# Kernel tuning notes

Measured on AMD Instinct MI355X. Metric: run time of the kernel, lower is better.

## Reference

```python
"""One inference step (1 layer) of a hybrid decoder: parallel-branch mixer layer with
(A) sliding-window grouped-query attention with learned per-head sinks (NoPE, banded blocks)
and (B) gated linear attention (GLA, low-rank data-dependent key-wise decay, chunked exact
per-token recurrence). Each branch has a Mamba-style SiLU gate path, a projection to D_MODEL,
a per-channel sigmoid merge gate, then one shared output projection. Pre-RMSNorm with
adaLN shift/scale/gate from a per-sequence conditioning vector; final RMSNorm.

Inputs:
  x_prompt (BATCH, SEQ, D_MODEL), x_sample (DEC_BATCH, DEC_SEQ, D_MODEL)
  cache_k_win, cache_v_win (DEPTH, DEC_BATCH, min(WINDOW, PAST_LEN), N_KV, HEAD_DIM)
  state_gla (DEPTH, DEC_BATCH, N_HEADS_B, DK_B, DV_B)
  c_prompt (BATCH, D_MODEL), c_sample (DEC_BATCH, D_MODEL), then weights.
Returns tuple:
  y_prompt (BATCH, SEQ, D_MODEL), y_sample (DEC_BATCH, DEC_SEQ, D_MODEL),
  k_win_prompt, v_win_prompt (DEPTH, BATCH, WINDOW, N_KV, HEAD_DIM)   last WINDOW k/v rows,
  gla_state_prompt (DEPTH, BATCH, N_HEADS_B, DK_B, DV_B)              final GLA state,
  k_win_sample, v_win_sample (DEPTH, DEC_BATCH, WINDOW, N_KV, HEAD_DIM) rolled window buffer,
  gla_state_sample (DEPTH, DEC_BATCH, N_HEADS_B, DK_B, DV_B)          updated GLA state.
"""
import jax, jax.numpy as jnp
from jax import lax
import numpy as np

D_MODEL = 4096
BATCH = 2
SEQ = 4096
DEPTH = 1
DEC_BATCH = 128
DEC_SEQ = 8
PAST_LEN = 8192

WIDTH_A = D_MODEL // 2
HEAD_DIM = 64
N_HEADS_A = WIDTH_A // HEAD_DIM
N_KV = N_HEADS_A // 8
GROUP = N_HEADS_A // N_KV
WINDOW = 128
ATTN_BLOCK = 128
WIDTH_B = D_MODEL // 2
N_HEADS_B = 4
DV_B = WIDTH_B // N_HEADS_B
KEY_B = WIDTH_B // 2
DK_B = KEY_B // N_HEADS_B
GATE_RANK = 16
GLA_TAU = 16.0
GLA_CHUNK = 64
EPS = 1e-6
NEG_INF = -1e30
PROJ_SIZES = (WIDTH_A, N_KV * HEAD_DIM, N_KV * HEAD_DIM, WIDTH_A, KEY_B, KEY_B, WIDTH_B, WIDTH_B, GATE_RANK, D_MODEL, D_MODEL)
PROJ_DIM = sum(PROJ_SIZES)


F32 = jnp.float32


def rms_norm(x, g):
    xf = x.astype(F32)
    y = xf * lax.rsqrt(jnp.mean(xf * xf, axis=-1, keepdims=True) + EPS)
    return (y * g.astype(F32)).astype(x.dtype)


def split_columns(p):
    idx = np.cumsum(PROJ_SIZES)[:-1].tolist()
    return jnp.split(p, idx, axis=-1)


def mixer_input(x, c, w_ada, b_ada, norm_gain, w_in):
    mod = jax.nn.silu(c) @ w_ada + b_ada
    shift, scale, gate = jnp.split(mod, 3, axis=-1)
    h = rms_norm(x, norm_gain) * (1 + scale[:, None, :]) + shift[:, None, :]
    return split_columns(h @ w_in), gate


def branch_tensors(parts, w_alpha2, b_alpha):
    qa, ka, va, za, qb, kb, vb, zb, r, ga, gb = parts
    N, L = qa.shape[:2]
    qa = qa.reshape(N, L, N_KV, GROUP, HEAD_DIM)
    ka = ka.reshape(N, L, N_KV, HEAD_DIM)
    va = va.reshape(N, L, N_KV, HEAD_DIM)
    qb = qb.reshape(N, L, N_HEADS_B, DK_B)
    kb = kb.reshape(N, L, N_HEADS_B, DK_B)
    vb = vb.reshape(N, L, N_HEADS_B, DV_B)
    log_a = (jax.nn.log_sigmoid((r @ w_alpha2 + b_alpha).astype(F32)) / GLA_TAU).reshape(N, L, N_HEADS_B, DK_B)
    return qa, ka, va, za, qb, kb, vb, zb, log_a, ga, gb


def window_mask(qpos, kpos):
    d = qpos[..., :, None] - kpos[..., None, :]
    return (d >= 0) & (d <= WINDOW) & (kpos[..., None, :] >= 0)


def sink_softmax(scores, mask, sink):
    s = jnp.where(mask, scores, NEG_INF)
    sink_col = jnp.broadcast_to(sink.astype(F32).reshape(N_KV, GROUP, 1, 1), s.shape[:-1] + (1,))
    p = jax.nn.softmax(jnp.concatenate([s, sink_col], axis=-1), axis=-1)
    return p[..., :-1]


def swa_prompt(q, k, v, sink):
    B, L = q.shape[:2]
    nb = L // ATTN_BLOCK
    qb = q.reshape(B, nb, ATTN_BLOCK, N_KV, GROUP, HEAD_DIM)

    def band(t):
        tb = t.reshape(B, nb, ATTN_BLOCK, N_KV, HEAD_DIM)
        prev = jnp.concatenate([jnp.zeros_like(tb[:, :1]), tb[:, :-1]], axis=1)
        return jnp.concatenate([prev, tb], axis=2)

    kb, vb = band(k), band(v)
    start = jnp.arange(nb)[:, None] * ATTN_BLOCK
    qpos = start + jnp.arange(ATTN_BLOCK)
    kpos = start - ATTN_BLOCK + jnp.arange(2 * ATTN_BLOCK)
    mask = window_mask(qpos, kpos)[None, :, None, None]
    scores = jnp.einsum('bnqhgd,bnkhd->bnhgqk', qb, kb, preferred_element_type=F32) * (HEAD_DIM ** -0.5)
    p = sink_softmax(scores, mask, sink).astype(v.dtype)
    o = jnp.einsum('bnhgqk,bnkhd->bnqhgd', p, vb)
    w = min(WINDOW, L)
    return o.reshape(B, L, WIDTH_A), k[:, -w:], v[:, -w:]


def swa_sample(q, k, v, k_cache, v_cache, sink):
    N, T = q.shape[:2]
    w = k_cache.shape[1]
    k_all = jnp.concatenate([k_cache.astype(k.dtype), k], axis=1)
    v_all = jnp.concatenate([v_cache.astype(v.dtype), v], axis=1)
    qpos = PAST_LEN + jnp.arange(T)
    kpos = PAST_LEN - w + jnp.arange(w + T)
    mask = window_mask(qpos, kpos)
    scores = jnp.einsum('bqhgd,bkhd->bhgqk', q, k_all, preferred_element_type=F32) * (HEAD_DIM ** -0.5)
    p = sink_softmax(scores, mask, sink).astype(v.dtype)
    o = jnp.einsum('bhgqk,bkhd->bqhgd', p, v_all)
    return o.reshape(N, T, WIDTH_A), k_all[:, -w:], v_all[:, -w:]


def gla_recurrent(q, k, v, log_a, s0, chunk):
    N, L = q.shape[:2]
    n = L // chunk

    def blocks(t):
        return jnp.moveaxis(t.astype(F32).reshape((N, n, chunk) + t.shape[2:]), 1, 0)

    qc, kc, vc, ac = blocks(q), blocks(k), blocks(v), blocks(log_a)
    causal = jnp.tril(jnp.ones((chunk, chunk), dtype=bool))

    def step(S, inp):
        qn, kn, vn, an = inp
        b = jnp.cumsum(an, axis=1)
        b_last = b[:, -1]
        q_t = qn * jnp.exp(b) * (DK_B ** -0.5)
        k_t = kn * jnp.exp(-b)
        k_d = kn * jnp.exp(b_last[:, None] - b)
        att = jnp.where(causal, jnp.einsum('nthd,nshd->nhts', q_t, k_t), 0.0)
        o = jnp.einsum('nhts,nshv->nthv', att, vn) + jnp.einsum('nthd,nhdv->nthv', q_t, S)
        S = jnp.exp(b_last)[..., None] * S + jnp.einsum('nshd,nshv->nhdv', k_d, vn)
        return S, o

    S, o = lax.scan(step, s0.astype(F32), (qc, kc, vc, ac))
    o = jnp.moveaxis(o, 0, 1).reshape(N, L, N_HEADS_B, DV_B)
    return o, S


def mixer_output(x, gate, o_a, za, o_b, zb, ga, gb, gla_gain, w_pa, w_pb, w_o):
    N, L = x.shape[:2]
    u_a = (o_a * jax.nn.silu(za)) @ w_pa
    on = o_b * lax.rsqrt(jnp.mean(o_b * o_b, axis=-1, keepdims=True) + EPS) * gla_gain.astype(F32).reshape(N_HEADS_B, DV_B)
    u_b = (on.reshape(N, L, WIDTH_B).astype(x.dtype) * jax.nn.silu(zb)) @ w_pb
    merged = jax.nn.sigmoid(ga) * u_a + jax.nn.sigmoid(gb) * u_b
    return x + gate[:, None, :] * (merged @ w_o)


def setup_inputs(seed: int = 0) -> dict:
    key = jax.random.key(seed)
    ks = jax.random.split(key, 20)
    w_buf = min(WINDOW, PAST_LEN)
    nrm = jax.random.normal
    return {
        "x_prompt": nrm(ks[0], (BATCH, SEQ, D_MODEL), F32),
        "x_sample": nrm(ks[1], (DEC_BATCH, DEC_SEQ, D_MODEL), F32),
        "cache_k_win": nrm(ks[2], (DEPTH, DEC_BATCH, w_buf, N_KV, HEAD_DIM), F32),
        "cache_v_win": nrm(ks[3], (DEPTH, DEC_BATCH, w_buf, N_KV, HEAD_DIM), F32),
        "state_gla": nrm(ks[4], (DEPTH, DEC_BATCH, N_HEADS_B, DK_B, DV_B), F32),
        "c_prompt": nrm(ks[5], (BATCH, D_MODEL), F32),
        "c_sample": nrm(ks[6], (DEC_BATCH, D_MODEL), F32),
        "w_ada": nrm(ks[7], (DEPTH, D_MODEL, 3 * D_MODEL), F32) * (0.5 * D_MODEL ** -0.5),
        "b_ada": nrm(ks[8], (DEPTH, 3 * D_MODEL), F32) * 0.01,
        "norm_gain": 1.0 + 0.01 * nrm(ks[9], (DEPTH, D_MODEL), F32),
        "w_in": nrm(ks[10], (DEPTH, D_MODEL, PROJ_DIM), F32) * (D_MODEL ** -0.5),
        "attn_sink": nrm(ks[11], (DEPTH, N_HEADS_A), F32),
        "w_alpha2": nrm(ks[12], (DEPTH, GATE_RANK, KEY_B), F32) * (GATE_RANK ** -0.5),
        "b_alpha": nrm(ks[13], (DEPTH, KEY_B), F32) * 0.1,
        "gla_norm_gain": 1.0 + 0.01 * nrm(ks[14], (DEPTH, WIDTH_B), F32),
        "w_proj_a": nrm(ks[15], (DEPTH, WIDTH_A, D_MODEL), F32) * (WIDTH_A ** -0.5),
        "w_proj_b": nrm(ks[16], (DEPTH, WIDTH_B, D_MODEL), F32) * (WIDTH_B ** -0.5),
        "w_out": nrm(ks[17], (DEPTH, D_MODEL, D_MODEL), F32) * (D_MODEL ** -0.5),
        "final_norm_gain": 1.0 + 0.01 * nrm(ks[18], (D_MODEL,), F32),
    }


def reference(x_prompt, x_sample, cache_k_win, cache_v_win, state_gla, c_prompt, c_sample,
              w_ada, b_ada, norm_gain, w_in, attn_sink, w_alpha2, b_alpha, gla_norm_gain,
              w_proj_a, w_proj_b, w_out, final_norm_gain):
    xp, xs = x_prompt, x_sample
    kp_l, vp_l, sp_l, ks_l, vs_l, ss_l = [], [], [], [], [], []
    for l in range(DEPTH):
        parts, gate = mixer_input(xp, c_prompt, w_ada[l], b_ada[l], norm_gain[l], w_in[l])
        qa, ka, va, za, qb, kb, vb, zb, log_a, ga, gb = branch_tensors(parts, w_alpha2[l], b_alpha[l])
        o_a, k_win, v_win = swa_prompt(qa, ka, va, attn_sink[l])
        s0 = jnp.zeros((xp.shape[0], N_HEADS_B, DK_B, DV_B), F32)
        o_b, s_fin = gla_recurrent(qb, kb, vb, log_a, s0, GLA_CHUNK)
        xp = mixer_output(xp, gate, o_a, za, o_b, zb, ga, gb, gla_norm_gain[l], w_proj_a[l], w_proj_b[l], w_out[l])
        kp_l.append(k_win)
        vp_l.append(v_win)
        sp_l.append(s_fin.astype(x_prompt.dtype))
        parts, gate = mixer_input(xs, c_sample, w_ada[l], b_ada[l], norm_gain[l], w_in[l])
        qa, ka, va, za, qb, kb, vb, zb, log_a, ga, gb = branch_tensors(parts, w_alpha2[l], b_alpha[l])
        o_a, k_win, v_win = swa_sample(qa, ka, va, cache_k_win[l], cache_v_win[l], attn_sink[l])
        o_b, s_fin = gla_recurrent(qb, kb, vb, log_a, state_gla[l], xs.shape[1])
        xs = mixer_output(xs, gate, o_a, za, o_b, zb, ga, gb, gla_norm_gain[l], w_proj_a[l], w_proj_b[l], w_out[l])
        ks_l.append(k_win)
        vs_l.append(v_win)
        ss_l.append(s_fin.astype(state_gla.dtype))
    y_prompt = rms_norm(xp, final_norm_gain)
    y_sample = rms_norm(xs, final_norm_gain)
    k_win_prompt = jnp.stack(kp_l, axis=0)
    v_win_prompt = jnp.stack(vp_l, axis=0)
    gla_state_prompt = jnp.stack(sp_l, axis=0)
    k_win_sample = jnp.stack(ks_l, axis=0)
    v_win_sample = jnp.stack(vs_l, axis=0)
    gla_state_sample = jnp.stack(ss_l, axis=0)
    return (y_prompt, y_sample, k_win_prompt, v_win_prompt, gla_state_prompt, k_win_sample, v_win_sample, gla_state_sample)
```

## Files before the change

kernel.hip:

```cpp
#include <hip/hip_runtime.h>
#include <cstdio>
#include <cstdint>

#ifndef MK_N_LAUNCHES
#define MK_N_LAUNCHES 1
#endif

#define GAS __attribute__((address_space(1)))
#define LAS __attribute__((address_space(3)))
typedef unsigned short bf16;
typedef unsigned v4u __attribute__((ext_vector_type(4)));
typedef unsigned v2u __attribute__((ext_vector_type(2)));
typedef float f32x2 __attribute__((ext_vector_type(2)));
typedef float f32x4 __attribute__((ext_vector_type(4)));
typedef float f32x16 __attribute__((ext_vector_type(16)));
typedef short bf16x8 __attribute__((ext_vector_type(8)));
typedef __bf16 bf16x2_t __attribute__((ext_vector_type(2)));
#define LDS_WAIT() asm volatile("s_waitcnt lgkmcnt(0)" ::: "memory")
#define VM_WAIT() asm volatile("s_waitcnt vmcnt(0)" ::: "memory")

__device__ __forceinline__ unsigned pk2(float lo, float hi) { f32x2 v = {lo, hi}; bf16x2_t b = __builtin_convertvector(v, bf16x2_t); return __builtin_bit_cast(unsigned, b); }
__device__ __forceinline__ bf16 f2bf(float f) { return (bf16)(pk2(f, 0.f) & 0xffffu); }
__device__ __forceinline__ float bf2f(bf16 b) { return __uint_as_float(((unsigned)b) << 16); }
__device__ __forceinline__ float bflo(unsigned w) { return __uint_as_float(w << 16); }
// ... 301 lines not shown
        else              { boff = WS_ZB;  ldc = 2048; ct = pn - 34; act = 1; }
        bf16* base = (bf16*)(ws + boff);
        const int col0 = ct * 256 + wc * 32 + 8 * fq;
#pragma unroll
        for (int ai = 0; ai < 2; ++ai)
#pragma unroll
            for (int m = 0; m < 4; ++m) { bf16* rowp = base + (size_t)(row0 + ai * 128 + m * 16) * ldc + col0;
#pragma unroll
                for (int bj = 0; bj < 2; ++bj) { f32x4 v0 = acc[ai][bj][m][0], v1 = acc[ai][bj][m][1];
                    if (act != 0) {
#pragma unroll
                        for (int j = 0; j < 4; ++j) { v0[j] *= sigmoidf_(v0[j]); v1[j] *= sigmoidf_(v1[j]); }
                    }
                    v4u w; w.x = pk2(v0[0], v0[1]); w.y = pk2(v0[2], v0[3]); w.z = pk2(v1[0], v1[1]); w.w = pk2(v1[2], v1[3]);
                    __builtin_nontemporal_store(w, (v4u*)(rowp + bj * 128)); } }
    }
};
struct EpiMerge {
    static constexpr bool PERM = true, HAS_MID = true; static constexpr int MT = 3, AUXB = 0;
    const bf16* sga; const bf16* sgb; bf16* out;
    __device__ __forceinline__ void mid(f32x4 (&acc)[2][2][MT][2], const pg8::Unit& u, int wr, int wc, int fr, int fq) const {
        int row0 = u.pm * (64 * MT) + wr * (16 * MT) + fr, col0 = u.pn * 256 + wc * 32 + 8 * fq;
        asm volatile("" : "+v"(row0), "+v"(col0));
#pragma unroll
        for (int ai = 0; ai < 2; ++ai)
#pragma unroll
            for (int m = 0; m < MT; ++m) { const size_t off = (size_t)(row0 + ai * (32 * MT) + m * 16) * DM + col0;
#pragma unroll
                for (int bj = 0; bj < 2; ++bj) { const v4u a = *(const v4u*)(sga + off + bj * 128);
                    const f32x4 r0 = {bflo(a.x), bfhi(a.x), bflo(a.y), bfhi(a.y)}, r1 = {bflo(a.z), bfhi(a.z), bflo(a.w), bfhi(a.w)};
                    acc[ai][bj][m][0] *= r0; acc[ai][bj][m][1] *= r1;
                    asm volatile("" ::: "memory"); } }
    }
    __device__ __forceinline__ void operator()(const f32x4 (&acc)[2][2][MT][2], const pg8::Unit& u, int wr, int wc, int fr, int fq) const {
        const int row0 = u.pm * (64 * MT) + wr * (16 * MT) + fr, col0 = u.pn * 256 + wc * 32 + 8 * fq;
#pragma unroll
        for (int ai = 0; ai < 2; ++ai)
#pragma unroll
            for (int m = 0; m < MT; ++m) { const size_t off = (size_t)(row0 + ai * (32 * MT) + m * 16) * DM + col0;
#pragma unroll
                for (int bj = 0; bj < 2; ++bj) { const v4u b = *(const v4u*)(sgb + off + bj * 128);
                    const f32x4 v0 = acc[ai][bj][m][0], v1 = acc[ai][bj][m][1];
                    v4u w; w.x = pk2(v0[0] * bflo(b.x), v0[1] * bfhi(b.x)); w.y = pk2(v0[2] * bflo(b.y), v0[3] * bfhi(b.y));
                    w.z = pk2(v1[0] * bflo(b.z), v1[1] * bfhi(b.z)); w.w = pk2(v1[2] * bflo(b.w), v1[3] * bfhi(b.w));
                    *(v4u*)(out + off + bj * 128) = w; } }
    }
};
struct EpiOut {
    static constexpr bool PERM = false, HAS_MID = false; static constexpr int MT = 3, AUXB = 0;
    const float* xp; const float* xs; const float* mod; bf16* y; float* ssq;
    __device__ __forceinline__ void operator()(const f32x4 (&acc)[2][2][MT][2], const pg8::Unit& u, int wr, int wc, int fr, int fq) const {
        const int col0 = u.pn * 256 + wc * 32 + 4 * fq;
#pragma unroll
        for (int ai = 0; ai < 2; ++ai)
#pragma unroll
            for (int m = 0; m < MT; ++m) { const int row = u.pm * (64 * MT) + ai * (32 * MT) + wr * (16 * MT) + m * 16 + fr;
                const float* xr = (row < NPR) ? xp + (size_t)row * DM : xs + (size_t)(row - NPR) * DM;
                const int seq = (row < NPR) ? (row >> 12) : 2 + ((row - NPR) >> 3);
                const float* gp = mod + (size_t)seq * 12288 + 8192;
                float s = 0.f;
#pragma unroll
                for (int bj = 0; bj < 2; ++bj)
#pragma unroll
                    for (int n = 0; n < 2; ++n) { const int c = col0 + bj * 128 + n * 16;
                        const f32x4 xv = *(const f32x4*)(xr + c), gv = *(const f32x4*)(gp + c);
                        const f32x4 o = xv + gv * acc[ai][bj][m][n];
                        v2u w; w.x = pk2(o[0], o[1]); w.y = pk2(o[2], o[3]);
                        *(v2u*)(y + (size_t)row * DM + c) = w;
                        s += (o[0] * o[0] + o[1] * o[1]) + (o[2] * o[2] + o[3] * o[3]); }
                s += __shfl_xor(s, 16); s += __shfl_xor(s, 32);
                if (fq == 0) ssq[(size_t)row * 64 + u.pn * 4 + wc] = s;
            }
    }
};

struct Args { const float* in[19]; float* out; unsigned char* ws; int ph_lo, ph_hi, ph_rep, pad_; };
#define FIN(k) (A.in[k])
struct Frame {
    LAS unsigned char* lds;
    int tid, lane, wave, blk, G;
    float* out; unsigned char* ws;
};

template <bool NTS>
__device__ __forceinline__ void p0_transpose_item(const float* W, int ldw, int k0, int n_src0, bf16* WT, int ldt, int drow0, int koff, LAS float* scr, int lane) {
    f32x4 v[16];
    const float* wp = W + (size_t)(k0 + (lane >> 4)) * ldw + n_src0 + (lane & 15) * 4;
#pragma unroll
    for (int i = 0; i < 16; ++i) v[i] = __builtin_nontemporal_load((const f32x4*)(wp + (size_t)(4 * i) * ldw));
#pragma unroll
    for (int i = 0; i < 16; ++i) { LAS float* s = scr + (4 * i + (lane >> 4)) * 65 + (lane & 15) * 4; s[0] = v[i][0]; s[1] = v[i][1]; s[2] = v[i][2]; s[3] = v[i][3]; }
    LDS_WAIT(); asm volatile("" ::: "memory");
    const int c = lane & 7;
#pragma unroll
    for (int j = 0; j < 8; ++j) { const int n = (lane >> 3) + 8 * j; const LAS float* s = scr + (8 * c) * 65 + n;
        v4u o; o.x = pk2(s[0 * 65], s[1 * 65]); o.y = pk2(s[2 * 65], s[3 * 65]); o.z = pk2(s[4 * 65], s[5 * 65]); o.w = pk2(s[6 * 65], s[7 * 65]);
        if (NTS) __builtin_nontemporal_store(o, (v4u*)(WT + (size_t)(drow0 + n) * ldt + koff + k0 + 8 * c)); else *(v4u*)(WT + (size_t)(drow0 + n) * ldt + koff + k0 + 8 * c) = o; }
    LDS_WAIT(); asm volatile("" ::: "memory");
}
__device__ __forceinline__ void phase0(Frame& F, const Args& A) {
    const size_t gt = (size_t)F.blk * 512 + F.tid, NT = (size_t)F.G * 512;
    bf16* CS = (bf16*)(F.ws + WS_CS); const float* cp = FIN(5); const float* cs = FIN(6);
    for (size_t i = gt; i < (size_t)160 * DM / 4; i += NT) { const int row = (int)(i >> 10), c4 = (int)(i & 1023) * 4;
        f32x4 v = {0.f, 0.f, 0.f, 0.f};
        if (row < 2) v = *(const f32x4*)(cp + (size_t)row * DM + c4); else if (row < NMOD) v = *(const f32x4*)(cs + (size_t)(row - 2) * DM + c4);
        v2u o; o.x = pk2(v[0] * sigmoidf_(v[0]), v[1] * sigmoidf_(v[1])); o.y = pk2(v[2] * sigmoidf_(v[2]), v[3] * sigmoidf_(v[3]));
        *(v2u*)(CS + (size_t)row * DM + c4) = o; }
    { f32x4* z = (f32x4*)(F.ws + WS_MOD); const f32x4 zero = {0.f, 0.f, 0.f, 0.f}; for (size_t i = gt; i < (size_t)NMOD * 12288 / 4; i += NT) z[i] = zero; }
}
__device__ __forceinline__ void p1_modgemm(Frame& F, const Args& A) {
    const float* w_ada = FIN(7); const float* b_ada = FIN(8);
    const bf16* CS = (const bf16*)(F.ws + WS_CS); float* MOD = (float*)(F.ws + WS_MOD);
    const int kq = F.blk & 3, j = F.lane & 31, hh = F.lane >> 5;
    const int n0 = (F.blk >> 2) * 256 + F.wave * 32;
    f32x16 acc[5];
#pragma unroll
    for (int mt = 0; mt < 5; ++mt)
#pragma unroll
        for (int r = 0; r < 16; ++r) acc[mt][r] = 0.f;
    const float* wp = w_ada + (size_t)(kq * 1024 + 8 * hh) * 12288 + n0 + j;
    const bf16* ap = CS + (size_t)j * DM + kq * 1024 + 8 * hh;
    float bn[32];
#pragma unroll
    for (int e = 0; e < 32; ++e) bn[e] = __builtin_nontemporal_load(wp + (size_t)((e >> 3) * 16 + (e & 7)) * 12288);
#pragma unroll 1
    for (int g4 = 0; g4 < 16; ++g4) {
        float bc[32];
#pragma unroll
        for (int e = 0; e < 32; ++e) bc[e] = bn[e];
        { const int gn = (g4 < 15) ? g4 + 1 : g4; const float* wq = wp + (size_t)(gn * 64) * 12288;
#pragma unroll
          for (int e = 0; e < 32; ++e) bn[e] = __builtin_nontemporal_load(wq + (size_t)((e >> 3) * 16 + (e & 7)) * 12288); }
#pragma unroll
        for (int s4 = 0; s4 < 4; ++s4) { const int ks = g4 * 4 + s4;
            v4u bw; bw.x = pk2(bc[8 * s4], bc[8 * s4 + 1]); bw.y = pk2(bc[8 * s4 + 2], bc[8 * s4 + 3]); bw.z = pk2(bc[8 * s4 + 4], bc[8 * s4 + 5]); bw.w = pk2(bc[8 * s4 + 6], bc[8 * s4 + 7]);
            const bf16x8 bf = __builtin_bit_cast(bf16x8, bw);
#pragma unroll
            for (int mt = 0; mt < 5; ++mt) { const bf16x8 af = *(const bf16x8*)(ap + (size_t)mt * 32 * DM + ks * 16);
                acc[mt] = __builtin_amdgcn_mfma_f32_32x32x16_bf16(af, bf, acc[mt], 0, 0, 0); }
            asm volatile("" ::: "memory"); }
    }
    { const float bias = (kq == 0) ? b_ada[n0 + j] : 0.f;
#pragma unroll
      for (int mt = 0; mt < 5; ++mt)
#pragma unroll
          for (int r = 0; r < 16; ++r) { const int row = 32 * mt + (r & 3) + 8 * (r >> 2) + 4 * hh;
              if (row < NMOD) atomicAdd(MOD + (size_t)row * 12288 + n0 + j, acc[mt][r] + bias); } }
}
constexpr int CW_TRN = 1024, CW_TRN2 = 1088;
template <int WHICH>
__device__ __forceinline__ void transpose_queue(Frame& F, const Args& A, unsigned* ctr) {
    LAS float* scr = (LAS float*)(F.lds + F.wave * 16896);
    const float* w_in = FIN(10); const float* w_pa = FIN(15); const float* w_pb = FIN(16); const float* w_out = FIN(17);
    bf16* WB1 = (bf16*)(F.ws + WS_WB1); bf16* WB2 = (bf16*)(F.ws + WS_WB2); bf16* WB3 = (bf16*)(F.ws + WS_WB3);
    constexpr int I1 = 64 * 168, I2 = 64 * 128, IA = 32 * 64, IB = 32 * 64, IO = 64 * 64;
    constexpr int NITEMS = WHICH == 0 ? (I1 + I2) : (IA + IB + IO);
    volatile LAS unsigned* MISC = (volatile LAS unsigned*)(F.lds + MISC_OFF);
    for (;;) {
        __syncthreads();
        if (F.tid == 0) MISC[17] = __hip_atomic_fetch_add(ctr, 32u, __ATOMIC_RELAXED, __HIP_MEMORY_SCOPE_AGENT);
        __syncthreads();
        const int base = __builtin_amdgcn_readfirstlane((int)MISC[17]);
        if (base >= NITEMS) break;
#pragma unroll 1
        for (int i4 = 0; i4 < 4; ++i4) { const int it = base + i4 * 8 + F.wave; if (it >= NITEMS) break;
            int r = it;
            if (WHICH == 0) {
                if (r < I1) { const int kb = r / 168, nb = r % 168; p0_transpose_item<false>(w_in, PROJ, 64 * kb, 64 * nb, WB1, DM, 64 * nb, 0, scr, F.lane); continue; } r -= I1;
                { const int kb = r / 128, nb = r % 128, gsel = nb >> 6, nb2 = nb & 63;
                  p0_transpose_item<false>(w_in, PROJ, 64 * kb, 10768 + 64 * nb, WB1, DM, 10752 + 256 * (nb2 >> 1) + 128 * gsel + 64 * (nb2 & 1), 0, scr, F.lane); }
            } else {
                if (r < IA) { const int kb = r / 64, nb = r % 64; p0_transpose_item<true>(w_pa, DM, 64 * kb, 64 * nb, WB2, DM, 64 * nb, 0, scr, F.lane); continue; } r -= IA;
                if (r < IB) { const int kb = r / 64, nb = r % 64; p0_transpose_item<true>(w_pb, DM, 64 * kb, 64 * nb, WB2, DM, 64 * nb, 2048, scr, F.lane); continue; } r -= IB;
                { const int kb = r / 64, nb = r % 64; p0_transpose_item<true>(w_out, DM, 64 * kb, 64 * nb, WB3, DM, 64 * nb, 0, scr, F.lane); }
            }
        }
    }
}
__device__ __forceinline__ void phase1(Frame& F, const Args& A, unsigned* ctl) {
    if (F.blk < 192) p1_modgemm(F, A);
    transpose_queue<0>(F, A, ctl + CW_TRN);
    const float* w_in = FIN(10); bf16* WB1 = (bf16*)(F.ws + WS_WB1);
    const size_t gt = (size_t)F.blk * 512 + F.tid, NT = (size_t)F.G * 512;
    for (size_t i = gt; i < (size_t)16 * DM; i += NT) { const int k = (int)(i >> 4), j = (int)(i & 15); WB1[(size_t)(18944 + j) * DM + k] = f2bf(w_in[(size_t)k * PROJ + 10752 + j]); }
    { v4u* z = (v4u*)(WB1 + (size_t)18960 * DM); const v4u zero = {0u, 0u, 0u, 0u}; for (size_t i = gt; i < (size_t)240 * DM * 2 / 16; i += NT) z[i] = zero; }
}

__device__ __forceinline__ const float* xrow_ptr(const float* xp, const float* xs, int row) { return (row < NPR) ? xp + (size_t)row * DM : xs + (size_t)(row - NPR) * DM; }
__device__ __forceinline__ int wave_rows(int nrow, int gw, int ngw, int& extra) {
    const int nfull = nrow / ngw, rem = nrow % ngw;
    const int e0 = (int)(((long)gw * rem) / ngw), e1 = (int)(((long)(gw + 1) * rem) / ngw);
    extra = (e1 > e0) ? nfull * ngw + e0 : -1;
    return nfull + (e1 > e0 ? 1 : 0);
}
__device__ __forceinline__ void phase2(Frame& F, const Args& A) {
    const float* xp = FIN(0); const float* xs = FIN(1); const float* ng = FIN(9);
    const float* MOD = (const float*)(F.ws + WS_MOD); bf16* H = (bf16*)(F.ws + WS_H);
    const int gw = F.blk * NWAVES + F.wave, NGW = F.G * NWAVES, lane = F.lane;
    LAS float* G1s = (LAS float*)F.lds; LAS float* SHs = (LAS float*)(F.lds + 32768);
    __syncthreads();
    for (int i = F.tid; i < 2048; i += 512) { const int sq = i >> 10, c = (i & 1023) * 4;
        const f32x4 g = *(const f32x4*)(ng + c), a = *(const f32x4*)(MOD + (size_t)sq * 12288 + 4096 + c), b = *(const f32x4*)(MOD + (size_t)sq * 12288 + c);
        *(LAS f32x4*)(G1s + sq * 4096 + c) = g * (a + 1.0f); *(LAS f32x4*)(SHs + sq * 4096 + c) = b; }
    __syncthreads();
    int extra; const int nr = wave_rows(NROW, gw, NGW, extra);
    if (nr == 0) return;
    const int nfull = NROW / NGW;
    auto rowof = [&](int i) { const int ic = (i < nr) ? i : nr - 1; return (ic < nfull) ? gw + ic * NGW : extra; };
    auto process = [&](const f32x4 (&v)[16], int row) {
        float s = 0.f;
#pragma unroll
        for (int q = 0; q < 16; ++q) s += (v[q][0] * v[q][0] + v[q][1] * v[q][1]) + (v[q][2] * v[q][2] + v[q][3] * v[q][3]);
        const float rstd = rsqrtf(wave_sum(s) * (1.0f / DM) + EPS);
        if (row < NPR) {
            const int sq = row >> 12;
#pragma unroll
            for (int q = 0; q < 16; ++q) { const int c = 4 * (lane + 64 * q);
                const f32x4 g1 = *(const LAS f32x4*)(G1s + sq * 4096 + c), b = *(const LAS f32x4*)(SHs + sq * 4096 + c);
                const f32x4 h = (v[q] * rstd) * g1 + b;
                v2u o; o.x = pk2(h[0], h[1]); o.y = pk2(h[2], h[3]);
                *(v2u*)(H + (size_t)row * DM + c) = o; }
        } else {
            const int seq = 2 + ((row - NPR) >> 3);
            const float* sh = MOD + (size_t)seq * 12288; const float* sc = sh + 4096;
// ... 185 lines not shown
    LAS float* TOT = (LAS float*)(F.lds + 4096);
    LAS unsigned char* Vs = F.lds + 8192;
    LAS bf16* QS = (LAS bf16*)(F.lds + 8192);
    LAS bf16* KS = (LAS bf16*)(F.lds + 8192 + 33792);
    LAS float* BS = (LAS float*)(F.lds + 8192 + 67584);
    int tz = F.tid; asm volatile("" : "+v"(tz));
    v4u vreg[8], qreg[4], kreg[4]; f32x4 rreg = {0.f, 0.f, 0.f, 0.f};
#pragma unroll
    for (int q = 0; q < 8; ++q) { const int p = tz + 512 * q, row = p >> 6, c = p & 63; vreg[q] = *(const v4u*)(VB + (row0 + row) * 2048 + h * 512 + c * 8); }
#pragma unroll
    for (int q = 0; q < 4; ++q) { const int p = tz + 512 * q, row = p >> 5, c = p & 31; const size_t off = (row0 + row) * 1024 + h * 256 + c * 8; qreg[q] = *(const v4u*)(QB + off); kreg[q] = *(const v4u*)(KB + off); }
    if (tz < 256) rreg = *(const f32x4*)(R + row0 * 16 + tz * 4);
    __syncthreads();
    if (tz < 256) *(LAS f32x4*)(Rs + tz * 4) = rreg;
#pragma unroll
    for (int q = 0; q < 8; ++q) { const int p = tz + 512 * q, row = p >> 6, c = p & 63; *(LAS v4u*)(Vs + row * 1040 + c * 16) = vreg[q]; }
    __syncthreads();
    { const LAS bf16* vcol = (const LAS bf16*)Vs + tz;
#pragma unroll
      for (int t8 = 0; t8 < 8; ++t8) { unsigned e[8];
#pragma unroll
          for (int k = 0; k < 8; ++k) e[k] = vcol[(t8 * 8 + k) * 520];
          v4u o; o.x = e[0] | (e[1] << 16); o.y = e[2] | (e[3] << 16); o.z = e[4] | (e[5] << 16); o.w = e[6] | (e[7] << 16);
          *(v4u*)(VT + (size_t)tz * 64 + t8 * 8) = o; } }
    const int dk = tz & 255, half = tz >> 8;
    { float wv[16];
#pragma unroll
      for (int j = 0; j < 16; ++j) wv[j] = w2[j * 1024 + h * 256 + dk];
      const float bias = ba[h * 256 + dk];
      float run = 0.f;
#pragma unroll 4
      for (int tt = 0; tt < 32; ++tt) { const int t = half * 32 + tt; const LAS float* rr = Rs + t * 16; float x = bias;
#pragma unroll
          for (int j4 = 0; j4 < 4; ++j4) { const f32x4 rv = *(const LAS f32x4*)(rr + 4 * j4); x += rv[0] * wv[4 * j4] + rv[1] * wv[4 * j4 + 1] + rv[2] * wv[4 * j4 + 2] + rv[3] * wv[4 * j4 + 3]; }
          run += log_sigmoid_(x) * 0.0625f; BS[t * 256 + dk] = run; }
      TOT[half * 256 + dk] = run; }
    __syncthreads();
#pragma unroll
    for (int q = 0; q < 4; ++q) { const int p = tz + 512 * q, row = p >> 5, c = p & 31; *(LAS v4u*)(QS + row * 264 + c * 8) = qreg[q]; *(LAS v4u*)(KS + row * 264 + c * 8) = kreg[q]; }
    __syncthreads();
    { const float tot0 = TOT[dk], tot1 = TOT[256 + dk];
      const float off = half ? tot0 : 0.f, blast = tot0 + tot1;
#pragma unroll 1
      for (int q8 = 0; q8 < 4; ++q8) { unsigned kd[4];
#pragma unroll
          for (int e = 0; e < 8; ++e) { const int t = half * 32 + q8 * 8 + e;
              const float b = BS[t * 256 + dk] + off;
              const float q = bf2f(QS[t * 264 + dk]), k = bf2f(KS[t * 264 + dk]);
              const bf16 qt = f2bf(q * __expf(b) * 0.0625f), kt = f2bf(k * __expf(-b)); const unsigned kdv = f2bf(k * __expf(blast - b));
              QS[t * 264 + dk] = qt; KS[t * 264 + dk] = kt;
              if (e & 1) kd[e >> 1] |= kdv << 16; else kd[e >> 1] = kdv; }
          v4u o; o.x = kd[0]; o.y = kd[1]; o.z = kd[2]; o.w = kd[3]; *(v4u*)(KDT + (size_t)dk * 64 + half * 32 + 8 * q8) = o; }
      if (half == 0) DEC[dk] = __expf(blast); }
    __syncthreads();
#pragma unroll
    for (int q = 0; q < 4; ++q) { const int p = tz + 512 * q, t = p >> 5, c = p & 31, jb = c >> 2, g4 = c & 3;
        const LAS bf16* sp = QS + t * 264 + 32 * jb + 4 * g4;
        const v2u lo = *(const LAS v2u*)(sp), hi = *(const LAS v2u*)(sp + 16);
        v4u o; o.x = lo.x; o.y = lo.y; o.z = hi.x; o.w = hi.y;
        *(v4u*)(QT + (size_t)t * 256 + c * 8) = o; }
    { const int c = tz & 15, gg = (tz >> 4) & 3;
#pragma unroll
      for (int x = 0; x < 2; ++x) { const int id = F.wave * 2 + x, ti = id >> 2, si = id & 3;
          f32x4 a = {0.f, 0.f, 0.f, 0.f};
          if (si <= ti) {
#pragma unroll
              for (int ks = 0; ks < 8; ++ks) { const bf16x8 ak = *(const LAS bf16x8*)(KS + (16 * si + c) * 264 + ks * 32 + 8 * gg), bqv = *(const LAS bf16x8*)(QS + (16 * ti + c) * 264 + ks * 32 + 8 * gg);
                  a = MFMA16(ak, bqv, a); } }
          const int t = 16 * ti + c, s0 = 16 * si + 4 * gg;
          v2u o; o.x = pk2(s0 <= t ? a[0] : 0.f, s0 + 1 <= t ? a[1] : 0.f); o.y = pk2(s0 + 2 <= t ? a[2] : 0.f, s0 + 3 <= t ? a[3] : 0.f);
          *(v2u*)(ATT + (size_t)t * 64 + s0) = o; } }
}

__device__ __forceinline__ void win_prompt(Frame& F, const Args& A) {
    const bf16* KA = (const bf16*)(F.ws + WS_KA); const bf16* VA = (const bf16*)(F.ws + WS_VA);
    const size_t gt = (size_t)F.blk * 512 + F.tid, NT = (size_t)F.G * 512;
    for (size_t i = gt; i < 65536; i += NT) { const int b = (int)(i >> 15), rem = (int)(i & 32767); const size_t src = (size_t)(b * SEQ + SEQ - 128) * 256 + rem;
        F.out[OUT_KWP + i] = bf2f(KA[src]); F.out[OUT_VWP + i] = bf2f(VA[src]); }
}

constexpr int SEQ_QT = 0, SEQ_KD = 32768, SEQ_AT = 65536, SEQ_DC = 73728, SEQ_BUF = 74752;
constexpr int SEQ_CW = 2;
constexpr int SEQ_DVG = 512 / (16 * SEQ_CW);
#define SEQ_BARRIER() do { asm volatile("s_waitcnt lgkmcnt(0)" ::: "memory"); __builtin_amdgcn_s_barrier(); asm volatile("" ::: "memory"); } while (0)
__device__ __forceinline__ void gla_seq_unit(Frame& F, const Args& A, int unit) {
    const int nh = unit & 7, dvg = unit >> 3, n = nh >> 2, h = nh & 3;
    const bf16* QTg = (const bf16*)(F.ws + WS_QT) + (size_t)nh * 64 * 16384;
    const bf16* KDg = (const bf16*)(F.ws + WS_KDT) + (size_t)nh * 64 * 16384;
    const bf16* ATg = (const bf16*)(F.ws + WS_ATT) + (size_t)nh * 64 * 4096;
    const float* DCg = (const float*)(F.ws + WS_DEC) + (size_t)nh * 64 * 256;
    const bf16* VTg = (const bf16*)(F.ws + WS_VT) + (size_t)nh * 64 * 32768;
    __syncthreads();
    if (F.wave >= 4) {
        const int lt = F.tid - 256;
        v4u rq[2][8], rk[2][8], ra[2][2]; f32x4 rd[2] = {{0.f, 0.f, 0.f, 0.f}, {0.f, 0.f, 0.f, 0.f}};
#define SEQ_LOAD(sx, chx) do { const bf16* q_ = QTg + (size_t)(chx) * 16384; const bf16* k_ = KDg + (size_t)(chx) * 16384; const bf16* a_ = ATg + (size_t)(chx) * 4096; \
        _Pragma("unroll") for (int i = 0; i < 8; ++i) { rq[sx][i] = *(const v4u*)(q_ + (size_t)(lt + 256 * i) * 8); rk[sx][i] = *(const v4u*)(k_ + (size_t)(lt + 256 * i) * 8); } \
        _Pragma("unroll") for (int i = 0; i < 2; ++i) ra[sx][i] = *(const v4u*)(a_ + (size_t)(lt + 256 * i) * 8); \
        if (lt < 64) rd[sx] = *(const f32x4*)(DCg + (size_t)(chx) * 256 + lt * 4); } while (0)
#define SEQ_WRITE(sx, bufx) do { LAS unsigned char* b_ = F.lds + (bufx) * SEQ_BUF; \
        _Pragma("unroll") for (int i = 0; i < 8; ++i) { const int p = lt + 256 * i; \
            { const int row = p >> 5, slot = p & 31; *(LAS v4u*)(b_ + SEQ_QT + row * 512 + ((slot ^ (row & 15)) << 4)) = rq[sx][i]; } \
            { const int row = p >> 3, slot = p & 7;  *(LAS v4u*)(b_ + SEQ_KD + row * 128 + ((slot ^ ((row >> 1) & 7)) << 4)) = rk[sx][i]; } } \
        _Pragma("unroll") for (int i = 0; i < 2; ++i) { const int p = lt + 256 * i, row = p >> 3, slot = p & 7; *(LAS v4u*)(b_ + SEQ_AT + row * 128 + ((slot ^ ((row >> 1) & 7)) << 4)) = ra[sx][i]; } \
        if (lt < 64) *(LAS f32x4*)(b_ + SEQ_DC + lt * 16) = rd[sx]; } while (0)
        SEQ_LOAD(0, 0); SEQ_WRITE(0, 0); SEQ_LOAD(1, 1); SEQ_LOAD(0, 2);
        SEQ_BARRIER();
        for (int ch = 0; ch < 64; ch += 2) {
            SEQ_WRITE(1, 1); if (ch + 3 < 64) SEQ_LOAD(1, ch + 3);
            SEQ_BARRIER();
            if (ch + 2 < 64) { SEQ_WRITE(0, 0); if (ch + 4 < 64) SEQ_LOAD(0, ch + 4); }
            SEQ_BARRIER();
        }
#undef SEQ_LOAD
#undef SEQ_WRITE
    } else if (F.wave >= SEQ_CW) {
        for (int ch = 0; ch < 65; ++ch) SEQ_BARRIER();
    } else {
        const int c = F.lane & 15, gg = F.lane >> 4, sa = (c >> 1) & 7;
        const int dv0 = dvg * (16 * SEQ_CW) + F.wave * 16;
        float* OB = (float*)(F.ws + WS_OB);
        f32x4 S[16];
#pragma unroll
        for (int i = 0; i < 16; ++i) S[i] = (f32x4){0.f, 0.f, 0.f, 0.f};
        const bf16* vtp = VTg + (size_t)(dv0 + c) * 64 + 8 * gg;
        bf16x8 vf[2], vn[2];
#pragma unroll
        for (int j = 0; j < 2; ++j) vf[j] = *(const bf16x8*)(vtp + 32 * j);
        SEQ_BARRIER();
        for (int ch = 0; ch < 64; ++ch) {
            const LAS unsigned char* b_ = F.lds + (ch & 1) * SEQ_BUF;
            { const int cn = (ch + 1 < 64) ? ch + 1 : ch;
#pragma unroll
              for (int j = 0; j < 2; ++j) vn[j] = *(const bf16x8*)(vtp + (size_t)cn * 32768 + 32 * j); }
#define SEQ_LDQ(dst, jx) do { _Pragma("unroll") for (int mt = 0; mt < 4; ++mt) dst[mt] = *(const LAS bf16x8*)(b_ + SEQ_QT + (16 * mt + c) * 512 + (((4 * (jx) + gg) ^ c) << 4)); } while (0)
#define SEQ_LDK(kd_, dd_, gx) do { _Pragma("unroll") for (int e = 0; e < 2; ++e) { dd_[e] = *(const LAS f32x4*)(b_ + SEQ_DC + (16 * (2 * (gx) + e) + 4 * gg) * 4); \
            _Pragma("unroll") for (int j = 0; j < 2; ++j) kd_[e][j] = *(const LAS bf16x8*)(b_ + SEQ_KD + (16 * (2 * (gx) + e) + c) * 128 + (((4 * j + gg) ^ sa) << 4)); } } while (0)
            f32x4 o[4];
            bf16x8 af[4][2], qf[2][4];
#pragma unroll
            for (int mt = 0; mt < 4; ++mt)
#pragma unroll
                for (int j = 0; j < 2; ++j) af[mt][j] = *(const LAS bf16x8*)(b_ + SEQ_AT + (16 * mt + c) * 128 + (((4 * j + gg) ^ sa) << 4));
            SEQ_LDQ(qf[0], 0);
            __builtin_amdgcn_sched_barrier(0);
#pragma unroll
            for (int mt = 0; mt < 4; ++mt) { f32x4 a = {0.f, 0.f, 0.f, 0.f}; a = MFMA16(af[mt][0], vf[0], a); a = MFMA16(af[mt][1], vf[1], a); o[mt] = a; }
            bf16x8 kf[2][2][2]; f32x4 dd[2][2];
#pragma unroll
            for (int j = 0; j < 8; ++j) {
                if (j < 7) SEQ_LDQ(qf[(j + 1) & 1], j + 1); else SEQ_LDK(kf[0], dd[0], 0);
                v4u sw; sw.x = pk2(S[2 * j][0], S[2 * j][1]); sw.y = pk2(S[2 * j][2], S[2 * j][3]); sw.z = pk2(S[2 * j + 1][0], S[2 * j + 1][1]); sw.w = pk2(S[2 * j + 1][2], S[2 * j + 1][3]);
                const bf16x8 sb = __builtin_bit_cast(bf16x8, sw);
                __builtin_amdgcn_sched_barrier(0);
#pragma unroll
                for (int mt = 0; mt < 4; ++mt) o[mt] = MFMA16(qf[j & 1][mt], sb, o[mt]);
                __builtin_amdgcn_sched_barrier(0);
            }
#pragma unroll
            for (int g2 = 0; g2 < 8; ++g2) {
                if (g2 < 7) SEQ_LDK(kf[(g2 + 1) & 1], dd[(g2 + 1) & 1], g2 + 1);
                __builtin_amdgcn_sched_barrier(0);
#pragma unroll
                for (int e = 0; e < 2; ++e) { f32x4 a = S[2 * g2 + e] * dd[g2 & 1][e]; a = MFMA16(kf[g2 & 1][e][0], vf[0], a); a = MFMA16(kf[g2 & 1][e][1], vf[1], a); S[2 * g2 + e] = a; }
                __builtin_amdgcn_sched_barrier(0);
            }
#undef SEQ_LDQ
// ... 302 lines not shown
```

Baseline: 2.120 ms.

## Stage modulation GEMM A operand through double-buffered LDS with explicit vmcnt pipelining

The adaLN modulation GEMM previously read its bf16 A operand (SiLU of the conditioning vectors) directly from global memory inside the MFMA loop. Each block now cooperatively loads 64-column slabs of that operand into double-buffered LDS. Weight loads for the next slab are ping-ponged between two register arrays, and explicit vmcnt waits plus barriers let global loads overlap with MFMA compute. This aims to cut redundant global A reads across waves and hide load latency. In exchange it adds block barriers, LDS usage and more register pressure.

```diff
diff --git a/kernel.hip b/kernel.hip
--- a/kernel.hip
+++ b/kernel.hip
@@ -407,6 +407,7 @@
     float* out; unsigned char* ws;
 };
 
+#define SEQ_BARRIER() do { asm volatile("s_waitcnt lgkmcnt(0)" ::: "memory"); __builtin_amdgcn_s_barrier(); asm volatile("" ::: "memory"); } while (0)
 template <bool NTS>
 __device__ __forceinline__ void p0_transpose_item(const float* W, int ldw, int k0, int n_src0, bf16* WT, int ldt, int drow0, int koff, LAS float* scr, int lane) {
     f32x4 v[16];
@@ -444,27 +445,50 @@
 #pragma unroll
         for (int r = 0; r < 16; ++r) acc[mt][r] = 0.f;
     const float* wp = w_ada + (size_t)(kq * 1024 + 8 * hh) * 12288 + n0 + j;
-    const bf16* ap = CS + (size_t)j * DM + kq * 1024 + 8 * hh;
-    float bn[32];
-#pragma unroll
-    for (int e = 0; e < 32; ++e) bn[e] = __builtin_nontemporal_load(wp + (size_t)((e >> 3) * 16 + (e & 7)) * 12288);
+    LAS unsigned char* AL = F.lds;
+    constexpr int ALB = 160 * 144;
+    const bf16* csp = CS + kq * 1024;
+#define P1_ASTAGE_LOAD(dst, g) do { _Pragma("unroll") for (int i_ = 0; i_ < 3; ++i_) { int p_ = F.tid + 512 * i_; p_ = p_ < 1280 ? p_ : 1279; \
+        dst[i_] = *(const GAS v4u*)((const GAS bf16*)csp + (size_t)(p_ >> 3) * DM + (g) * 64 + (p_ & 7) * 8); } } while (0)
+#define P1_ASTAGE_WRITE(src, b) do { _Pragma("unroll") for (int i_ = 0; i_ < 3; ++i_) { int p_ = F.tid + 512 * i_; p_ = p_ < 1280 ? p_ : 1279; \
+        *(LAS v4u*)(AL + (b) * ALB + (p_ >> 3) * 144 + (p_ & 7) * 16) = src[i_]; } } while (0)
+    v4u sa[3];
+    P1_ASTAGE_LOAD(sa, 0);
+    asm volatile("" ::: "memory");
+    float bA[32], bB[32];
+    const GAS float* wu = (const GAS float*)w_ada + (size_t)(kq * 1024) * 12288 + n0;
+    const int loff = (8 * hh) * 12288 + j;
+#define P1_BLOAD(dst, g) do { const GAS float* wq_ = wu + (size_t)((g) * 64) * 12288; \
+        _Pragma("unroll") for (int e = 0; e < 32; ++e) dst[e] = __builtin_nontemporal_load(wq_ + (size_t)((e >> 3) * 16 + (e & 7)) * 12288 + loff); } while (0)
+#define P1_COMPUTE(bc, b) do { const LAS unsigned char* ab_ = AL + (b) * ALB + j * 144 + hh * 16; \
+        _Pragma("unroll") for (int s4 = 0; s4 < 4; ++s4) { \
+            v4u bw; bw.x = pk2(bc[8 * s4], bc[8 * s4 + 1]); bw.y = pk2(bc[8 * s4 + 2], bc[8 * s4 + 3]); bw.z = pk2(bc[8 * s4 + 4], bc[8 * s4 + 5]); bw.w = pk2(bc[8 * s4 + 6], bc[8 * s4 + 7]); \
+            const bf16x8 bf = __builtin_bit_cast(bf16x8, bw); \
+            _Pragma("unroll") for (int mt = 0; mt < 5; ++mt) { const bf16x8 af = *(const LAS bf16x8*)(ab_ + mt * 32 * 144 + s4 * 32); \
+                acc[mt] = __builtin_amdgcn_mfma_f32_32x32x16_bf16(af, bf, acc[mt], 0, 0, 0); } \
+            asm volatile("" ::: "memory"); } } while (0)
+#define P1_HALF(bcur, bnext, bufcur, gnext) do { \
+        P1_ASTAGE_LOAD(sa, gnext); asm volatile("" ::: "memory"); \
+        P1_BLOAD(bnext, gnext); \
+        asm volatile("s_waitcnt vmcnt(35)" ::: "memory"); \
+        P1_COMPUTE(bcur, bufcur); \
+        asm volatile("s_waitcnt vmcnt(32)" ::: "memory"); \
+        P1_ASTAGE_WRITE(sa, (bufcur) ^ 1); \
+        SEQ_BARRIER(); } while (0)
+    P1_BLOAD(bA, 0);
+    asm volatile("s_waitcnt vmcnt(32)" ::: "memory");
+    P1_ASTAGE_WRITE(sa, 0);
+    SEQ_BARRIER();
 #pragma unroll 1
-    for (int g4 = 0; g4 < 16; ++g4) {
-        float bc[32];
-#pragma unroll
-        for (int e = 0; e < 32; ++e) bc[e] = bn[e];
-        { const int gn = (g4 < 15) ? g4 + 1 : g4; const float* wq = wp + (size_t)(gn * 64) * 12288;
-#pragma unroll
-          for (int e = 0; e < 32; ++e) bn[e] = __builtin_nontemporal_load(wq + (size_t)((e >> 3) * 16 + (e & 7)) * 12288); }
-#pragma unroll
-        for (int s4 = 0; s4 < 4; ++s4) { const int ks = g4 * 4 + s4;
-            v4u bw; bw.x = pk2(bc[8 * s4], bc[8 * s4 + 1]); bw.y = pk2(bc[8 * s4 + 2], bc[8 * s4 + 3]); bw.z = pk2(bc[8 * s4 + 4], bc[8 * s4 + 5]); bw.w = pk2(bc[8 * s4 + 6], bc[8 * s4 + 7]);
-            const bf16x8 bf = __builtin_bit_cast(bf16x8, bw);
-#pragma unroll
-            for (int mt = 0; mt < 5; ++mt) { const bf16x8 af = *(const bf16x8*)(ap + (size_t)mt * 32 * DM + ks * 16);
-                acc[mt] = __builtin_amdgcn_mfma_f32_32x32x16_bf16(af, bf, acc[mt], 0, 0, 0); }
-            asm volatile("" ::: "memory"); }
-    }
+    for (int g4 = 0; g4 < 16; g4 += 2) {
+        P1_HALF(bA, bB, 0, g4 + 1);
+        { const int gn = (g4 + 2 < 16) ? g4 + 2 : 15; P1_HALF(bB, bA, 1, gn); }
+    }
+#undef P1_BLOAD
+#undef P1_COMPUTE
+#undef P1_HALF
+#undef P1_ASTAGE_LOAD
+#undef P1_ASTAGE_WRITE
     { const float bias = (kq == 0) ? b_ada[n0 + j] : 0.f;
 #pragma unroll
       for (int mt = 0; mt < 5; ++mt)
@@ -816,7 +840,6 @@
 constexpr int SEQ_QT = 0, SEQ_KD = 32768, SEQ_AT = 65536, SEQ_DC = 73728, SEQ_BUF = 74752;
 constexpr int SEQ_CW = 2;
 constexpr int SEQ_DVG = 512 / (16 * SEQ_CW);
-#define SEQ_BARRIER() do { asm volatile("s_waitcnt lgkmcnt(0)" ::: "memory"); __builtin_amdgcn_s_barrier(); asm volatile("" ::: "memory"); } while (0)
 __device__ __forceinline__ void gla_seq_unit(Frame& F, const Args& A, int unit) {
     const int nh = unit & 7, dvg = unit >> 3, n = nh >> 2, h = nh & 3;
     const bf16* QTg = (const bf16*)(F.ws + WS_QT) + (size_t)nh * 64 * 16384;
```

New measurement: 2.092 ms. Within noise of the previous version (-1.4%).
